# Optimization experiments

Measured on AMD Instinct MI355X. Metric: run time of the kernel, lower is better.

The kernel has to match this reference:

```python
"""One inference step of a 2-layer interleaved hybrid decoder: layer 0 = gated multi-scale retention (RetNet), layer 1 = gated Mamba-2 SSD mixer. Each layer: x + Mixer(RMSNorm(x)); final RMSNorm. Same weights serve a prompt group and a sample group.

Inputs:
  x_prompt   (BATCH, SEQ, D_MODEL)         positions 0..SEQ-1, fresh sequences (zero initial state)
  x_sample   (DEC_BATCH, DEC_SEQ, D_MODEL)  positions PAST_LEN..PAST_LEN+DEC_SEQ-1
  state_ret  (N_RET_LAYERS, DEC_BATCH, RET_HEADS, RET_DK, RET_DV)   retention recurrent state
  state_ssm  (N_SSM_LAYERS, DEC_BATCH, SSM_HEADS, SSM_DSTATE, SSM_HEADDIM)  SSD state (N x P per head)
  state_conv (N_SSM_LAYERS, DEC_BATCH, SSM_CONV-1, SSM_CONVDIM)  last (width-1) pre-conv x/B/C rows
  followed by the weights.
Output tuple (y_prompt, y_sample, ret_prompt, ret_sample, ssm_prompt, ssm_sample, conv_prompt, conv_sample):
  y_prompt    (BATCH, SEQ, D_MODEL)
  y_sample    (DEC_BATCH, DEC_SEQ, D_MODEL)
  ret_prompt  (N_RET_LAYERS, BATCH, RET_HEADS, RET_DK, RET_DV)
  ret_sample  (N_RET_LAYERS, DEC_BATCH, RET_HEADS, RET_DK, RET_DV)
  ssm_prompt  (N_SSM_LAYERS, BATCH, SSM_HEADS, SSM_DSTATE, SSM_HEADDIM)
  ssm_sample  (N_SSM_LAYERS, DEC_BATCH, SSM_HEADS, SSM_DSTATE, SSM_HEADDIM)
  conv_prompt (N_SSM_LAYERS, BATCH, SSM_CONV-1, SSM_CONVDIM)
  conv_sample (N_SSM_LAYERS, DEC_BATCH, SSM_CONV-1, SSM_CONVDIM)
"""
import math
import jax, jax.numpy as jnp
from jax import lax

D_MODEL = 1024
BATCH = 8
SEQ = 2048
DEPTH = 2
DEC_BATCH = 128
DEC_SEQ = 8
PAST_LEN = 16384

N_MIXERS = 2
N_RET_LAYERS = (DEPTH + 1) // 2
N_SSM_LAYERS = DEPTH // 2
RET_HEADS = 4
RET_DK = D_MODEL // RET_HEADS
RET_DV = 2 * RET_DK
RET_VW = RET_HEADS * RET_DV
RET_IN = 2 * RET_HEADS * RET_DK + 2 * RET_VW
SSM_DINNER = 2 * D_MODEL
SSM_HEADDIM = 64
SSM_HEADS = SSM_DINNER // SSM_HEADDIM
SSM_GROUPS = 8
SSM_DSTATE = 128
SSM_CONV = 4
SSM_CONVDIM = SSM_DINNER + 2 * SSM_GROUPS * SSM_DSTATE
SSM_IN = 2 * SSM_DINNER + 2 * SSM_GROUPS * SSM_DSTATE + SSM_HEADS
CHUNK = 128
ROPE_BASE = 10000.0
EPS = 1e-6


def _rms(x, axis=-1):
    xf = x.astype(jnp.float32)
    return xf * lax.rsqrt(jnp.mean(xf * xf, axis=axis, keepdims=True) + EPS)


def rmsnorm(x, g):
    return (_rms(x) * g.astype(jnp.float32)).astype(x.dtype)


def rope(x, pos):
    half = x.shape[-1] // 2
    freqs = ROPE_BASE ** (-jnp.arange(half, dtype=jnp.float32) / half)
    ang = pos.astype(jnp.float32)[:, None] * freqs[None, :]
    cos = jnp.cos(ang)[None, :, None, :]
    sin = jnp.sin(ang)[None, :, None, :]
    xf = x.astype(jnp.float32)
    x1, x2 = xf[..., :half], xf[..., half:]
    return jnp.concatenate([x1 * cos - x2 * sin, x1 * sin + x2 * cos], axis=-1).astype(x.dtype)


def chunked_linear_recurrence(q, k, v, log_a, s0):
    """Exact chunkwise form of S_t = a_t S_{t-1} + k_t^T v_t, o_t = q_t S_t.
    q, k (B, L, H, dk); v (B, L, H, dv); log_a (B, L, H); s0 (B, H, dk, dv)."""
    b, L, h, dk = q.shape
    dv = v.shape[-1]
    c = CHUNK if L % CHUNK == 0 else L
    n = L // c

    def to_chunks(t):
        return jnp.moveaxis(t.astype(jnp.float32).reshape((b, n, c) + t.shape[2:]), 1, 0)

    qs, ks, vs, las = to_chunks(q), to_chunks(k), to_chunks(v), to_chunks(log_a)
    mask = jnp.tril(jnp.ones((c, c), dtype=bool))

    def step(s, inp):
        qc, kc, vc, lac = inp
        cum = jnp.cumsum(lac, axis=1)
        cum_t = jnp.moveaxis(cum, 1, 2)
        diff = cum_t[..., :, None] - cum_t[..., None, :]
        decay = jnp.exp(jnp.where(mask, diff, -jnp.inf))
        scores = jnp.einsum('bihd,bjhd->bhij', qc, kc) * decay
        intra = jnp.einsum('bhij,bjhe->bihe', scores, vc)
        cross = jnp.einsum('bihd,bhde->bihe', qc, s) * jnp.exp(cum)[..., None]
        tail = jnp.exp(cum[:, -1:, :] - cum)
        s_new = jnp.exp(cum[:, -1, :])[..., None, None] * s + jnp.einsum('bjhd,bjh,bjhe->bhde', kc, tail, vc)
        return s_new, intra + cross

    s_fin, out = lax.scan(step, s0.astype(jnp.float32), (qs, ks, vs, las))
    out = jnp.moveaxis(out, 0, 1).reshape(b, L, h, dv)
    return out.astype(v.dtype), s_fin.astype(s0.dtype)


def retention_layer(h, s0, pos, w_in, head_norm, w_out):
    b, L, _ = h.shape
    proj = h @ w_in
    qk = RET_HEADS * RET_DK
    q = proj[..., :qk].reshape(b, L, RET_HEADS, RET_DK)
    k = proj[..., qk:2 * qk].reshape(b, L, RET_HEADS, RET_DK)
    v = proj[..., 2 * qk:2 * qk + RET_VW].reshape(b, L, RET_HEADS, RET_DV)
    gate = proj[..., 2 * qk + RET_VW:]
    q = rope(q, pos)
    k = rope(k, pos) * (RET_DK ** -0.5)
    log_gamma = jnp.log(1.0 - 2.0 ** (-5.0 - jnp.arange(RET_HEADS, dtype=jnp.float32)))
    log_a = jnp.broadcast_to(log_gamma, (b, L, RET_HEADS))
    o, s_new = chunked_linear_recurrence(q, k, v, log_a, s0)
    o = (_rms(o).reshape(b, L, RET_VW) * head_norm.astype(jnp.float32)).astype(h.dtype)
    return (o * jax.nn.silu(gate)) @ w_out, s_new


def trunk(x, ret_states, ssm_states, conv_states, pos, ret_norm, ret_w_in, ret_head_norm, ret_w_out,
          ssm_norm, ssm_w_in, ssm_conv_w, ssm_conv_b, ssm_dt_bias, ssm_a_log, ssm_d, ssm_gate_norm,
          ssm_w_out, final_norm):
    h = x
    ret_new, ssm_new, conv_new = [], [], []
    for i in range(DEPTH):
        j = i // N_MIXERS
        if i % N_MIXERS == 0:
            out, s = retention_layer(rmsnorm(h, ret_norm[j]), ret_states[j], pos,
                                     ret_w_in[j], ret_head_norm[j], ret_w_out[j])
            ret_new.append(s)
        else:
            out, s, cv = ssd_layer_full(rmsnorm(h, ssm_norm[j]), ssm_states[j], conv_states[j],
                                        ssm_w_in[j], ssm_conv_w[j], ssm_conv_b[j], ssm_dt_bias[j],
                                        ssm_a_log[j], ssm_d[j], ssm_gate_norm[j], ssm_w_out[j])
            ssm_new.append(s)
            conv_new.append(cv)
        h = h + out
    return rmsnorm(h, final_norm), jnp.stack(ret_new), jnp.stack(ssm_new), jnp.stack(conv_new)


def ssd_layer_full(h, s0, conv0, w_in, conv_w, conv_b, dt_bias, a_log, d_skip, gate_norm, w_out):
    b, L, _ = h.shape
    proj = h @ w_in
    z = proj[..., :SSM_DINNER]
    xbc = proj[..., SSM_DINNER:SSM_DINNER + SSM_CONVDIM]
    dt_raw = proj[..., SSM_DINNER + SSM_CONVDIM:]
    xpad = jnp.concatenate([conv0.astype(xbc.dtype), xbc], axis=1)
    conv = conv_b
    for w in range(SSM_CONV):
        conv = conv + xpad[:, w:w + L] * conv_w[w]
    xbc_c = jax.nn.silu(conv)
    new_conv = xpad[:, L:]
    gn = SSM_GROUPS * SSM_DSTATE
    rep = SSM_HEADS // SSM_GROUPS
    xs = xbc_c[..., :SSM_DINNER].reshape(b, L, SSM_HEADS, SSM_HEADDIM)
    bm = jnp.repeat(xbc_c[..., SSM_DINNER:SSM_DINNER + gn].reshape(b, L, SSM_GROUPS, SSM_DSTATE), rep, axis=2)
    cm = jnp.repeat(xbc_c[..., SSM_DINNER + gn:].reshape(b, L, SSM_GROUPS, SSM_DSTATE), rep, axis=2)
    dt = jax.nn.softplus(dt_raw.astype(jnp.float32) + dt_bias.astype(jnp.float32))
    log_a = dt * (-jnp.exp(a_log.astype(jnp.float32)))
    v = xs * dt[..., None].astype(xs.dtype)
    y, s_new = chunked_linear_recurrence(cm, bm, v, log_a, s0)
    y = (y + xs * d_skip[:, None]).reshape(b, L, SSM_DINNER)
    g = y * jax.nn.silu(z)
    g = _rms(g.reshape(b, L, SSM_GROUPS, SSM_DINNER // SSM_GROUPS)).reshape(b, L, SSM_DINNER)
    g = (g * gate_norm.astype(jnp.float32)).astype(h.dtype)
    return g @ w_out, s_new, new_conv


def setup_inputs(seed: int = 0) -> dict:
    key = jax.random.key(seed)
    ks = jax.random.split(key, 24)
    nr, ns = N_RET_LAYERS, N_SSM_LAYERS
    f32 = jnp.float32
    dt0 = jnp.exp(jax.random.uniform(ks[17], (ns, SSM_HEADS), f32) * (math.log(0.1) - math.log(0.001)) + math.log(0.001))
    return {
        "x_prompt": jax.random.normal(ks[0], (BATCH, SEQ, D_MODEL), f32),
        "x_sample": jax.random.normal(ks[1], (DEC_BATCH, DEC_SEQ, D_MODEL), f32),
        "state_ret": 0.1 * jax.random.normal(ks[2], (nr, DEC_BATCH, RET_HEADS, RET_DK, RET_DV), f32),
        "state_ssm": 0.1 * jax.random.normal(ks[3], (ns, DEC_BATCH, SSM_HEADS, SSM_DSTATE, SSM_HEADDIM), f32),
        "state_conv": jax.random.normal(ks[4], (ns, DEC_BATCH, SSM_CONV - 1, SSM_CONVDIM), f32),
        "ret_norm": 1.0 + 0.02 * jax.random.normal(ks[5], (nr, D_MODEL), f32),
        "ret_w_in": jax.random.normal(ks[6], (nr, D_MODEL, RET_IN), f32) * D_MODEL ** -0.5,
        "ret_head_norm": 1.0 + 0.02 * jax.random.normal(ks[7], (nr, RET_VW), f32),
        "ret_w_out": jax.random.normal(ks[8], (nr, RET_VW, D_MODEL), f32) * RET_VW ** -0.5,
        "ssm_norm": 1.0 + 0.02 * jax.random.normal(ks[9], (ns, D_MODEL), f32),
        "ssm_w_in": jax.random.normal(ks[10], (ns, D_MODEL, SSM_IN), f32) * D_MODEL ** -0.5,
        "ssm_conv_w": jax.random.normal(ks[11], (ns, SSM_CONV, SSM_CONVDIM), f32) * SSM_CONV ** -0.5,
        "ssm_conv_b": 0.01 * jax.random.normal(ks[12], (ns, SSM_CONVDIM), f32),
        "ssm_dt_bias": dt0 + jnp.log(-jnp.expm1(-dt0)),
        "ssm_a_log": jnp.log(jax.random.uniform(ks[13], (ns, SSM_HEADS), f32, 1.0, 16.0)),
        "ssm_d": 1.0 + 0.02 * jax.random.normal(ks[14], (ns, SSM_HEADS), f32),
        "ssm_gate_norm": 1.0 + 0.02 * jax.random.normal(ks[15], (ns, SSM_DINNER), f32),
        "ssm_w_out": jax.random.normal(ks[16], (ns, SSM_DINNER, D_MODEL), f32) * SSM_DINNER ** -0.5,
        "final_norm": 1.0 + 0.02 * jax.random.normal(ks[18], (D_MODEL,), f32),
    }


def reference(x_prompt, x_sample, state_ret, state_ssm, state_conv, ret_norm, ret_w_in, ret_head_norm,
              ret_w_out, ssm_norm, ssm_w_in, ssm_conv_w, ssm_conv_b, ssm_dt_bias, ssm_a_log, ssm_d,
              ssm_gate_norm, ssm_w_out, final_norm):
    weights = (ret_norm, ret_w_in, ret_head_norm, ret_w_out, ssm_norm, ssm_w_in, ssm_conv_w, ssm_conv_b,
               ssm_dt_bias, ssm_a_log, ssm_d, ssm_gate_norm, ssm_w_out, final_norm)
    bp = x_prompt.shape[0]
    dt = x_prompt.dtype
    ret0 = jnp.zeros((N_RET_LAYERS, bp, RET_HEADS, RET_DK, RET_DV), dt)
    ssm0 = jnp.zeros((N_SSM_LAYERS, bp, SSM_HEADS, SSM_DSTATE, SSM_HEADDIM), dt)
    conv0 = jnp.zeros((N_SSM_LAYERS, bp, SSM_CONV - 1, SSM_CONVDIM), dt)
    pos_p = jnp.arange(x_prompt.shape[1], dtype=jnp.int32)
    pos_s = PAST_LEN + jnp.arange(x_sample.shape[1], dtype=jnp.int32)
    y_prompt, ret_p, ssm_p, conv_p = trunk(x_prompt, ret0, ssm0, conv0, pos_p, *weights)
    y_sample, ret_s, ssm_s, conv_s = trunk(x_sample, state_ret, state_ssm, state_conv, pos_s, *weights)
    return (y_prompt, y_sample, ret_p, ret_s, ssm_p, ssm_s, conv_p, conv_s)
```

## Files before the change

kernel.hip:

```cpp
#include <hip/hip_runtime.h>
#include <hip/hip_cooperative_groups.h>
#include <stdint.h>
#include <stdio.h>
namespace cg = cooperative_groups;

typedef __attribute__((ext_vector_type(8))) short bf16x8;
typedef __attribute__((ext_vector_type(4))) short s16x4;
typedef __attribute__((ext_vector_type(4))) float f32x4;
typedef unsigned short u16;
typedef __attribute__((ext_vector_type(4))) unsigned int u32x4;
typedef __attribute__((ext_vector_type(2))) unsigned int u32x2;

#define NTHR 512
#define T_TOK 17408
#define NPROMPT 16384
#define LDS_BYTES 143360
#define PROJ_LD 6208

constexpr size_t OFF_WT0 = 0;
constexpr size_t OFF_WT1 = OFF_WT0 + (size_t)6144 * 1024 * 2;
constexpr size_t OFF_WT2 = OFF_WT1 + (size_t)1024 * 2048 * 2;
constexpr size_t OFF_WT3 = OFF_WT2 + (size_t)6272 * 1024 * 2;
constexpr size_t OFF_ROPE = OFF_WT3 + (size_t)1024 * 2048 * 2;
constexpr size_t OFF_H = OFF_ROPE + (size_t)2056 * 128 * 8;
// ... 7 lines not shown
constexpr size_t OFF_DT = OFF_DTRAW + (size_t)T_TOK * 32 * 4;
constexpr size_t OFF_CUM = OFF_DT + (size_t)T_TOK * 32 * 4;
constexpr size_t OFF_BAR = OFF_CUM + (size_t)T_TOK * 32 * 4;

constexpr size_t OUT_Y = 0;
constexpr size_t OUT_RETP = 17825792;
constexpr size_t OUT_RETS = 22020096;
constexpr size_t OUT_SSMP = 89128960;
constexpr size_t OUT_SSMS = 91226112;
constexpr size_t OUT_CONVP = 124780544;
constexpr size_t OUT_CONVS = 124878848;

struct Params {
  const float *x_prompt, *x_sample, *state_ret, *state_ssm, *state_conv, *ret_norm, *ret_w_in, *ret_head_norm,
      *ret_w_out, *ssm_norm, *ssm_w_in, *ssm_conv_w, *ssm_conv_b, *ssm_dt_bias, *ssm_a_log, *ssm_d, *ssm_gate_norm,
      *ssm_w_out, *final_norm;
  float* out;
  unsigned char* ws;
  long long phase_lo, phase_hi, dup, tidx, wv;
};

typedef __bf16 bf16x2_t __attribute__((ext_vector_type(2)));
typedef float f32x2_t __attribute__((ext_vector_type(2)));
__device__ __forceinline__ u16 f2bf(float f) {
  __bf16 r = (__bf16)f;
  return __builtin_bit_cast(u16, r);
}
__device__ __forceinline__ float bf2f(u16 h) { return __uint_as_float(((uint32_t)h) << 16); }
__device__ __forceinline__ uint32_t pack2(float a, float b) {
  f32x2_t v = {a, b};
  bf16x2_t r = __builtin_convertvector(v, bf16x2_t);
  return __builtin_bit_cast(uint32_t, r);
}
__device__ __forceinline__ float silu(float x) { return x * __builtin_amdgcn_rcpf(1.0f + __expf(-x)); }
__device__ __forceinline__ float row16_sum(float v) {
  v += __builtin_bit_cast(float, __builtin_amdgcn_update_dpp(0, __builtin_bit_cast(int, v), 0xB1, 0xF, 0xF, true));
  v += __builtin_bit_cast(float, __builtin_amdgcn_update_dpp(0, __builtin_bit_cast(int, v), 0x4E, 0xF, 0xF, true));
  v += __builtin_bit_cast(float, __builtin_amdgcn_update_dpp(0, __builtin_bit_cast(int, v), 0x124, 0xF, 0xF, true));
  v += __builtin_bit_cast(float, __builtin_amdgcn_update_dpp(0, __builtin_bit_cast(int, v), 0x128, 0xF, 0xF, true));
  return v;
}
__device__ __forceinline__ float wave_sum(float v) {
#pragma unroll
  for (int o = 32; o > 0; o >>= 1) v += __shfl_xor(v, o);
  return v;
}
__device__ __forceinline__ const float* xrow(const Params& p, int r) {
  return r < NPROMPT ? p.x_prompt + (size_t)r * 1024 : p.x_sample + (size_t)(r - NPROMPT) * 1024;
}
__device__ __forceinline__ s16x4 trread(const unsigned char* ptr) {
  return __builtin_amdgcn_ds_read_tr16_b64_v4i16((s16x4 __attribute__((address_space(3)))*)ptr);
}
__device__ __forceinline__ bf16x8 cat8(s16x4 a, s16x4 b) {
  bf16x8 r;
  r[0] = a[0]; r[1] = a[1]; r[2] = a[2]; r[3] = a[3];
  r[4] = b[0]; r[5] = b[1]; r[6] = b[2]; r[7] = b[3];
  return r;
}
__device__ __forceinline__ bf16x8 trfrag(const unsigned char* img, int rs, int kbase, int nbase, int lane) {
  const int g = lane >> 4, q = (lane & 15) >> 2, pp = lane & 3;
  const unsigned char* a = img + (kbase + 8 * g + q) * rs + (nbase + 4 * pp) * 2;
  s16x4 t0 = trread(a);
  s16x4 t1 = trread(a + 4 * rs);
  return cat8(t0, t1);
}

// ... 171 lines not shown
      unsigned char* base = smem;
#pragma unroll
      for (int i = 0; i < 4; ++i) *(u32x4*)(base + (srow + 64 * i) * LR + skc * 16) = ra[0][i];
#pragma unroll
      for (int i = 0; i < 2; ++i) *(u32x4*)(base + BM * LR + (srow + 64 * i) * LR + skc * 16) = rb[0][i];
    }
    __syncthreads();

    f32x4 acc[4][4];
    f32x4 accT[4][4];
#pragma unroll
    for (int i = 0; i < 4; ++i)
#pragma unroll
      for (int j = 0; j < 4; ++j) {
        acc[i][j] = (f32x4){0.f, 0.f, 0.f, 0.f};
        accT[i][j] = (f32x4){0.f, 0.f, 0.f, 0.f};
      }

    for (int kt2 = 0; kt2 < KT; kt2 += 2) {
#pragma unroll
     for (int par = 0; par < 2; ++par) {
      const int kt = kt2 + par;
      if (kt + 2 < KT) {
#pragma unroll
        for (int i = 0; i < 4; ++i) ra[par][i] = *(const u32x4*)(ap + (size_t)(64 * i) * K + (kt + 2) * BK);
#pragma unroll
        for (int i = 0; i < 2; ++i) rb[par][i] = *(const u32x4*)(bp + (size_t)(64 * i) * K + (kt + 2) * BK);
      }
      const unsigned char* abase = smem + par * BUFB + (wm * 64 + l15) * LR + g * 16;
      const unsigned char* bbase = smem + par * BUFB + BM * LR + (wn * 64 + l15) * LR + g * 16;
      if (!skip_mma)
#pragma unroll
      for (int ks = 0; ks < 2; ++ks) {
        bf16x8 af[4], bfr[4];
#pragma unroll
        for (int mf = 0; mf < 4; ++mf) af[mf] = *(const bf16x8*)(abase + mf * 16 * LR + ks * 64);
#pragma unroll
        for (int nf = 0; nf < 4; ++nf) bfr[nf] = *(const bf16x8*)(bbase + nf * 16 * LR + ks * 64);
#pragma unroll
        for (int mf = 0; mf < 4; ++mf)
#pragma unroll
          for (int nf = 0; nf < 4; ++nf)
            acc[mf][nf] = __builtin_amdgcn_mfma_f32_16x16x32_bf16(af[mf], bfr[nf], acc[mf][nf], 0, 0, 0);
      }
      if (NH > 0) {
        const int per = KT / NH;
        if (((kt + 1) % per) == 0) {
          const int h = (kt + 1) / per - 1;
#pragma unroll
          for (int mf = 0; mf < 4; ++mf)
#pragma unroll
            for (int r = 0; r < 4; ++r) {
              float s = rstdS[(wm * 64 + mf * 16 + 4 * g + r) * NH + h];
#pragma unroll
              for (int nf = 0; nf < 4; ++nf) {
                accT[mf][nf][r] += s * acc[mf][nf][r];
                acc[mf][nf][r] = 0.f;
              }
            }
        }
      }
      if (kt + 1 < KT) {
        unsigned char* base = smem + (par ^ 1) * BUFB;
#pragma unroll
        for (int i = 0; i < 4; ++i) *(u32x4*)(base + (srow + 64 * i) * LR + skc * 16) = ra[par ^ 1][i];
#pragma unroll
        for (int i = 0; i < 2; ++i) *(u32x4*)(base + BM * LR + (srow + 64 * i) * LR + skc * 16) = rb[par ^ 1][i];
      }
      __syncthreads();
     }
    }

#pragma unroll
    for (int mf = 0; mf < 4; ++mf) {
      __builtin_amdgcn_sched_barrier(0);
      float rvv[4][4];
// ... 328 lines not shown
#undef BAR
#undef SCHED
}

__device__ __forceinline__ void unpack8(const u32x4 u, float* xv) {
  xv[0] = bf2f((u16)(u.x & 0xffff)); xv[1] = bf2f((u16)(u.x >> 16));
  xv[2] = bf2f((u16)(u.y & 0xffff)); xv[3] = bf2f((u16)(u.y >> 16));
  xv[4] = bf2f((u16)(u.z & 0xffff)); xv[5] = bf2f((u16)(u.z >> 16));
  xv[6] = bf2f((u16)(u.w & 0xffff)); xv[7] = bf2f((u16)(u.w >> 16));
}

__device__ void phase_conv(const Params& p, unsigned char* smem, const int rep) {
  const int tid = (int)p.tidx;
  const float* dtraw = (const float*)(p.ws + OFF_DTRAW);
  float* dtv = (float*)(p.ws + OFF_DT);
  float* cumv = (float*)(p.ws + OFF_CUM);
  {
    float* laS = (float*)smem;
    const int tok = tid >> 3, h0 = (tid & 7) * 4;
    const float4 bias = *(const float4*)(p.ssm_dt_bias + h0);
    const float4 al = *(const float4*)(p.ssm_a_log + h0);
    const float4 an = make_float4(-expf(al.x), -expf(al.y), -expf(al.z), -expf(al.w));
    for (int sc = blockIdx.x; sc < 384; sc += gridDim.x) {
      int row0, len;
      if (sc < 256) { row0 = sc * 64; len = 64; } else { row0 = NPROMPT + (sc - 256) * 8; len = 8; }
      if (tok < len) {
        const float4 x = *(const float4*)(dtraw + (size_t)(row0 + tok) * 32 + h0);
        float4 dt;
        { float v = x.x + bias.x; dt.x = v > 20.f ? v : log1pf(expf(v)); }
        { float v = x.y + bias.y; dt.y = v > 20.f ? v : log1pf(expf(v)); }
        { float v = x.z + bias.z; dt.z = v > 20.f ? v : log1pf(expf(v)); }
        { float v = x.w + bias.w; dt.w = v > 20.f ? v : log1pf(expf(v)); }
        *(float4*)(dtv + (size_t)(row0 + tok) * 32 + h0) = dt;
        *(float4*)(laS + tok * 32 + h0) = make_float4(dt.x * an.x, dt.y * an.y, dt.z * an.z, dt.w * an.w);
      }
      __syncthreads();
      if (tok < len) {
        float4 c = make_float4(0.f, 0.f, 0.f, 0.f);
        for (int t = 0; t <= tok; ++t) {
          const float4 v = *(const float4*)(laS + t * 32 + h0);
          c.x += v.x; c.y += v.y; c.z += v.z; c.w += v.w;
        }
        *(float4*)(cumv + (size_t)(row0 + tok) * 32 + h0) = c;
      }
      __syncthreads();
    }
  }
  const u16* proj = (const u16*)(p.ws + OFF_PROJ);
  u16* xbcc = (u16*)(p.ws + OFF_XBCC);
  const int gtid = blockIdx.x * NTHR + tid;
  const int ch0 = (gtid & 511) * 8, rb = gtid >> 9;
  float wgt[4][8], bs[8];
#pragma unroll
  for (int wv = 0; wv < 4; ++wv) {
    const float4 w0 = *(const float4*)(p.ssm_conv_w + (size_t)wv * 4096 + ch0);
    const float4 w1 = *(const float4*)(p.ssm_conv_w + (size_t)wv * 4096 + ch0 + 4);
    wgt[wv][0] = w0.x; wgt[wv][1] = w0.y; wgt[wv][2] = w0.z; wgt[wv][3] = w0.w;
    wgt[wv][4] = w1.x; wgt[wv][5] = w1.y; wgt[wv][6] = w1.z; wgt[wv][7] = w1.w;
  }
  {
    const float4 b0 = *(const float4*)(p.ssm_conv_b + ch0), b1 = *(const float4*)(p.ssm_conv_b + ch0 + 4);
    bs[0] = b0.x; bs[1] = b0.y; bs[2] = b0.z; bs[3] = b0.w; bs[4] = b1.x; bs[5] = b1.y; bs[6] = b1.z; bs[7] = b1.w;
  }
  const int rows_per = T_TOK / (int)(gridDim.x * NTHR / 512);
  for (int rr = 0; rr < rep; ++rr) {
    float hm3[8], hm2[8], hm1[8];
    const int rbeg = rb * rows_per;
// ... 29 lines not shown
            }
#pragma unroll
            for (int q = 0; q < 8; ++q) {
              if (k == 1) hm1[q] = hv[q];
              if (k == 2) hm2[q] = hv[q];
              if (k == 3) hm3[q] = hv[q];
            }
          }
        }
        float xc[8], o[8];
        unpack8(cur[q4], xc);
#pragma unroll
        for (int q = 0; q < 8; ++q) {
          const float a = bs[q] + hm3[q] * wgt[0][q] + hm2[q] * wgt[1][q] + hm1[q] * wgt[2][q] + xc[q] * wgt[3][q];
          o[q] = silu(a);
          hm3[q] = hm2[q]; hm2[q] = hm1[q]; hm1[q] = xc[q];
        }
        u32x4 ov;
        ov.x = pack2(o[0], o[1]); ov.y = pack2(o[2], o[3]); ov.z = pack2(o[4], o[5]); ov.w = pack2(o[6], o[7]);
        *(u32x4*)(xbcc + (size_t)row * 4096 + ch0) = ov;
      }
#pragma unroll
      for (int q = 0; q < 4; ++q) cur[q] = nxt[q];
    }
  }
}

template <int DK, int MODE>
__device__ void rec_prompt_item(const Params& p, const int item, unsigned char* smem) {
  constexpr int QS = (DK + 16) * 2;
  constexpr int VS = 160, PS = 144;
  constexpr int MF = DK / 128;
  constexpr int KS = DK / 32;
  constexpr int NQ = DK / 64;
  constexpr int CPR = DK / 8;
  unsigned char* Qs = smem;
  unsigned char* Ks = Qs + 64 * QS;
  unsigned char* STs = Ks + 64 * QS;
  unsigned char* Vs = STs + 64 * QS;
  unsigned char* Vts = Vs + 64 * VS;
  unsigned char* Ps = Vts + 64 * VS;
  float* cumS = (float*)(Ps + 64 * PS);
  float* uS = cumS + 64;

  const int tid = (int)p.tidx, lane = tid & 63, w = tid >> 6;
  const int l15 = lane & 15, g = lane >> 4;
  const int b = item >> 5;
  const int h = (MODE == 0) ? ((item >> 3) & 3) : (item & 31);
  const int s = (MODE == 0) ? (item & 7) : 0;
  const int row0 = b * 2048;

  const u16* src;
  int sstride, qcol, kcol, vcol;
  if (MODE == 0) {
    src = (const u16*)(p.ws + OFF_PROJ); sstride = PROJ_LD;
    qcol = h * 256; kcol = 1024 + h * 256; vcol = 2048 + h * 512 + s * 64;
  } else {
    src = (const u16*)(p.ws + OFF_XBCC); sstride = 4096;
    qcol = 3072 + (h >> 2) * 128; kcol = 2048 + (h >> 2) * 128; vcol = h * 64;
  }
  const float* dtv = (const float*)(p.ws + OFF_DT);
  const float* cumv = (const float*)(p.ws + OFF_CUM);
  const float lg = (MODE == 0) ? logf(1.0f - exp2f(-5.0f - (float)h)) : 0.f;

  const int vrow = tid >> 3, vkc = tid & 7;
  const int jt = tid & 63;

  constexpr int NSET = (MODE == 1) ? 2 : 1;
  u32x4 rq[2][NQ], rk[2][NQ], rv[2];
  float pcj[2] = {0.f, 0.f}, puj[2] = {1.f, 1.f}, pclast[2] = {0.f, 0.f}, pct[2] = {0.f, 0.f}, put[2] = {1.f, 1.f};
  u16 gz[2][2][4];
  const u16* gsrc = (const u16*)(p.ws + OFF_PROJ);
  const int gcol = (MODE == 0) ? (4096 + h * 512 + s * 64) : (h * 64);
  const int fi = w >> 1, fe0 = 2 * (w & 1);
  const int fis = (int)p.wv >> 1, fe0s = 2 * ((int)p.wv & 1);
  const int dw = w * (DK / 8);

#define PF_ISSUE(SET, RBASE)                                                                       \
  {                                                                                                \
    const int rb_ = (RBASE);                                                                       \
    _Pragma("unroll") for (int i = 0; i < NQ; ++i) {                                               \
      int c_ = tid + NTHR * i, rr_ = c_ / CPR, kc_ = c_ % CPR;                                     \
      rq[SET][i] = *(const u32x4*)(src + (size_t)(rb_ + rr_) * sstride + qcol + kc_ * 8);          \
      rk[SET][i] = *(const u32x4*)(src + (size_t)(rb_ + rr_) * sstride + kcol + kc_ * 8);          \
    }                                                                                              \
    rv[SET] = *(const u32x4*)(src + (size_t)(rb_ + vrow) * sstride + vcol + vkc * 8);              \
    if (MODE == 1) {                                                                               \
      pcj[SET] = cumv[(size_t)(rb_ + vrow) * 32 + h]; puj[SET] = dtv[(size_t)(rb_ + vrow) * 32 + h]; \
      pclast[SET] = cumv[(size_t)(rb_ + 63) * 32 + h];                                             \
      pct[SET] = cumv[(size_t)(rb_ + jt) * 32 + h]; put[SET] = dtv[(size_t)(rb_ + jt) * 32 + h];   \
    }                                                                                              \
    _Pragma("unroll") for (int x = 0; x < 2; ++x)                                                  \
      _Pragma("unroll") for (int r = 0; r < 4; ++r)                                                \
        gz[SET][x][r] = gsrc[(size_t)(rb_ + 16 * fi + 4 * g + r) * PROJ_LD + gcol + 16 * (fe0 + x) + l15]; \
  }

  f32x4 S[MF][4];
#pragma unroll
  for (int i = 0; i < MF; ++i)
#pragma unroll
    for (int j = 0; j < 4; ++j) S[i][j] = (f32x4){0.f, 0.f, 0.f, 0.f};

  float gnv[2];
  const float dsk = (MODE == 1) ? p.ssm_d[h] : 0.f;
#pragma unroll
  for (int x = 0; x < 2; ++x) {
    const int e = 16 * (fe0 + x) + l15;
    gnv[x] = (MODE == 0) ? p.ret_head_norm[h * 512 + s * 64 + e] : p.ssm_gate_norm[h * 64 + e];
  }

  PF_ISSUE(0, row0)
  if (NSET == 2) PF_ISSUE(1, row0 + 64)

  for (int c2 = 0; c2 < 32; c2 += 2) {
#pragma unroll
   for (int par2 = 0; par2 < 2; ++par2) {
    const int par = par2 & (NSET - 1);
    const int c = c2 + par2;
    const int r0 = row0 + c * 64;
#pragma unroll
    for (int i = 0; i < NQ; ++i) {
      int cc = tid + NTHR * i, rr = cc / CPR, kc = cc % CPR;
      *(u32x4*)(Qs + rr * QS + kc * 16) = rq[par][i];
      *(u32x4*)(Ks + rr * QS + kc * 16) = rk[par][i];
    }
    {
      const u32x4 rvv = rv[par];
      *(u32x4*)(Vs + vrow * VS + vkc * 16) = rvv;
      float cj, uj, cl;
      if (MODE == 0) { cj = (float)(vrow + 1) * lg; uj = 1.f; cl = 64.f * lg; } else { cj = pcj[par]; uj = puj[par]; cl = pclast[par]; }
      const float wj = uj * __expf(cl - cj);
      u32x4 o;
      o.x = pack2(bf2f((u16)(rvv.x & 0xffff)) * wj, bf2f((u16)(rvv.x >> 16)) * wj);
      o.y = pack2(bf2f((u16)(rvv.y & 0xffff)) * wj, bf2f((u16)(rvv.y >> 16)) * wj);
      o.z = pack2(bf2f((u16)(rvv.z & 0xffff)) * wj, bf2f((u16)(rvv.z >> 16)) * wj);
      o.w = pack2(bf2f((u16)(rvv.w & 0xffff)) * wj, bf2f((u16)(rvv.w >> 16)) * wj);
      *(u32x4*)(Vts + vrow * VS + vkc * 16) = o;
    }
    if (tid < 64) {
      if (MODE == 0) { cumS[tid] = (float)(tid + 1) * lg; uS[tid] = 1.f; } else { cumS[tid] = pct[par]; uS[tid] = put[par]; }
    }
#pragma unroll
    for (int mf = 0; mf < MF; ++mf)
#pragma unroll
      for (int nf = 0; nf < 4; ++nf) {
        u32x2 o;
        o.x = pack2(S[mf][nf][0], S[mf][nf][1]);
        o.y = pack2(S[mf][nf][2], S[mf][nf][3]);
        *(u32x2*)(STs + (16 * nf + l15) * QS + (dw + 16 * mf + 4 * g) * 2) = o;
      }
    u16 gzc[2][4];
#pragma unroll
    for (int x = 0; x < 2; ++x)
#pragma unroll
      for (int r = 0; r < 4; ++r) gzc[x][r] = gz[par][x][r];
    __syncthreads();
    if (c + NSET < 32) PF_ISSUE(par, r0 + 64 * NSET)
    f32x4 sc[2], cr[2];
#pragma unroll
    for (int x = 0; x < 2; ++x) { sc[x] = (f32x4){0.f, 0.f, 0.f, 0.f}; cr[x] = (f32x4){0.f, 0.f, 0.f, 0.f}; }
#pragma unroll 4
    for (int ks = 0; ks < KS; ++ks) {
      const bf16x8 a = *(const bf16x8*)(Qs + (16 * fi + l15) * QS + ks * 64 + g * 16);
      bf16x8 bk[2], bs[2];
#pragma unroll
      for (int x = 0; x < 2; ++x) {
        bk[x] = *(const bf16x8*)(Ks + (16 * (fe0 + x) + l15) * QS + ks * 64 + g * 16);
        bs[x] = *(const bf16x8*)(STs + (16 * (fe0 + x) + l15) * QS + ks * 64 + g * 16);
      }
#pragma unroll
      for (int x = 0; x < 2; ++x) {
        sc[x] = __builtin_amdgcn_mfma_f32_16x16x32_bf16(a, bk[x], sc[x], 0, 0, 0);
        cr[x] = __builtin_amdgcn_mfma_f32_16x16x32_bf16(a, bs[x], cr[x], 0, 0, 0);
      }
    }
    float ci[4];
#pragma unroll
    for (int r = 0; r < 4; ++r) ci[r] = cumS[16 * fi + 4 * g + r];
#pragma unroll
    for (int x = 0; x < 2; ++x) {
      const int fj = fe0 + x;
      const int j = 16 * fj + l15;
      const float cj = cumS[j], uj = uS[j];
#pragma unroll
      for (int r = 0; r < 4; ++r) {
        const int i = 16 * fi + 4 * g + r;
        float v = 0.f;
        if (j <= i) v = sc[x][r] * __expf(ci[r] - cj) * uj;
        *(u16*)(Ps + i * PS + j * 2) = f2bf(v);
      }
    }
    {
      const float atot = __expf(cumS[63]);
#pragma unroll
      for (int mf = 0; mf < MF; ++mf)
#pragma unroll
        for (int nf = 0; nf < 4; ++nf)
#pragma unroll
          for (int r = 0; r < 4; ++r) S[mf][nf][r] *= atot;
#pragma unroll
      for (int ks = 0; ks < 2; ++ks) {
        bf16x8 af[MF], bfv[4];
#pragma unroll
        for (int mf = 0; mf < MF; ++mf) af[mf] = trfrag(Ks, QS, 32 * ks, dw + 16 * mf, lane);
#pragma unroll
        for (int nf = 0; nf < 4; ++nf) bfv[nf] = trfrag(Vts, VS, 32 * ks, 16 * nf, lane);
#pragma unroll
        for (int mf = 0; mf < MF; ++mf)
#pragma unroll
          for (int nf = 0; nf < 4; ++nf)
            S[mf][nf] = __builtin_amdgcn_mfma_f32_16x16x32_bf16(af[mf], bfv[nf], S[mf][nf], 0, 0, 0);
      }
    }
    __syncthreads();
    f32x4 in[2];
#pragma unroll
    for (int x = 0; x < 2; ++x) in[x] = (f32x4){0.f, 0.f, 0.f, 0.f};
#pragma unroll
    for (int ks = 0; ks < 2; ++ks) {
      const bf16x8 a = *(const bf16x8*)(Ps + (16 * fi + l15) * PS + ks * 64 + g * 16);
      bf16x8 bv[2];
#pragma unroll
      for (int x = 0; x < 2; ++x) bv[x] = trfrag(Vs, VS, 32 * ks, 16 * (fe0 + x), lane);
#pragma unroll
      for (int x = 0; x < 2; ++x) in[x] = __builtin_amdgcn_mfma_f32_16x16x32_bf16(a, bv[x], in[x], 0, 0, 0);
    }
    {
      float ss[4] = {0.f, 0.f, 0.f, 0.f};
      u16* aout = (u16*)(p.ws + OFF_A2);
      float* parts = (float*)(p.ws + OFF_PARTS);
#pragma unroll
      for (int x = 0; x < 2; ++x) {
        const int e = 16 * (fe0 + x) + l15;
        const float gn = gnv[x];
        const int ocol = (MODE == 0) ? (h * 512 + s * 64 + e) : (h * 64 + e);
#pragma unroll
        for (int r = 0; r < 4; ++r) {
          const int i = 16 * fi + 4 * g + r;
          float o = in[x][r] + cr[x][r] * __expf(ci[r]);
          const float gv = bf2f(gzc[x][r]);
          float val;
          if (MODE == 0) {
            ss[r] += o * o;
            val = o * gn * silu(gv);
          } else {
            const float xs = bf2f(*(const u16*)(Vs + i * VS + e * 2));
            const float y = o + xs * dsk;
            const float gg = y * silu(gv);
            ss[r] += gg * gg;
            val = gg * gn;
          }
          aout[(size_t)(r0 + i) * 2048 + ocol] = f2bf(val);
        }
      }
#pragma unroll
      for (int r = 0; r < 4; ++r) {
        const float v = row16_sum(ss[r]);
        if (l15 == 0) {
          const int i = 16 * fi + 4 * g + r;
          const int slot = (MODE == 0) ? (h * 16 + s * 2 + (w & 1)) : ((h >> 2) * 8 + (h & 3) * 2 + (w & 1));
          parts[(size_t)(r0 + i) * 64 + slot] = v;
        }
      }
    }
    __syncthreads();
   }
  }
#undef PF_ISSUE
  {
    float* so;
    int pitch;
    if (MODE == 0) { so = p.out + OUT_RETP + ((size_t)(b * 4 + h) * 256) * 512 + s * 64; pitch = 512; }
    else { so = p.out + OUT_SSMP + ((size_t)(b * 32 + h) * 128) * 64; pitch = 64; }
#pragma unroll
    for (int mf = 0; mf < MF; ++mf)
#pragma unroll
      for (int nf = 0; nf < 4; ++nf)
#pragma unroll
        for (int r = 0; r < 4; ++r)
          so[(size_t)(dw + 16 * mf + 4 * g + r) * pitch + 16 * nf + l15] = S[mf][nf][r];
  }
}

#define SAMPLE_DECODE(ITEM, B_, H_, S_)                              \
  const int B_ = (ITEM) >> 5;                                        \
// ... 47 lines not shown
  const u16* gsrc = (const u16*)(p.ws + OFF_PROJ) + vz;
  const float* dtv = (const float*)(p.ws + OFF_DT) + vz;
  const float* cumv = (const float*)(p.ws + OFF_CUM) + vz;
  u16* aout = (u16*)(p.ws + OFF_A2);
  float* parts = (float*)(p.ws + OFF_PARTS);

  u32x4 rqk[2] = {(u32x4){0u, 0u, 0u, 0u}, (u32x4){0u, 0u, 0u, 0u}}, rv[2] = {(u32x4){0u, 0u, 0u, 0u}, (u32x4){0u, 0u, 0u, 0u}};
  f32x4 sv[2][NB][4];
  u16 gzs[2] = {0, 0};
  float pcu[2] = {0.f, 0.f}, pvc[2] = {0.f, 0.f}, pvu[2] = {1.f, 1.f}, pvl[2] = {0.f, 0.f};
  const int nitems = 4096 * rep;
  const int G = (int)gridDim.x;
  if ((int)blockIdx.x < nitems) SAMPLE_ISSUE(0, ((int)blockIdx.x & 4095) + vz)
  for (int itb = blockIdx.x; itb < nitems; itb += 2 * G) {
#pragma unroll
   for (int par = 0; par < 2; ++par) {
    const int item0 = itb + par * G;
    if (item0 < nitems) {
    if (item0 + G < nitems) SAMPLE_ISSUE(par ^ 1, ((item0 + G) & 4095) + vz)
    __builtin_amdgcn_sched_barrier(0);
    const int item = (item0 & 4095) + vz;
    SAMPLE_DECODE(item, b, h, s)
    const int row0 = NPROMPT + b * 8;
    const u16 gzv = gzs[par];
    const u32x4 rqkc = rqk[par], rvc = rv[par];
    float* qS = (float*)smem + par * SET_FLOATS;
    float* kS = qS + 8 * DK;
    float* vS = kS + 8 * DK;
    float* scS = vS + 512;
    float* redS = scS + 64;
    float* cuS = redS + 4096;
    u16* kTb = (u16*)(cuS + 64);
    u16* vwTb = kTb + DK * 8;
    const float lgh = (MODE == 0) ? logf(1.0f - exp2f(-5.0f - (float)h)) : 0.f;
    if (tid < 2 * DK) {
      const int which = tid / DK, c = tid % DK;
      float* dst = (which ? kS : qS) + (c / CPR) * DK + (c % CPR) * 8;
      dst[0] = bf2f((u16)(rqkc.x & 0xffff)); dst[1] = bf2f((u16)(rqkc.x >> 16));
      dst[2] = bf2f((u16)(rqkc.y & 0xffff)); dst[3] = bf2f((u16)(rqkc.y >> 16));
      dst[4] = bf2f((u16)(rqkc.z & 0xffff)); dst[5] = bf2f((u16)(rqkc.z >> 16));
      dst[6] = bf2f((u16)(rqkc.w & 0xffff)); dst[7] = bf2f((u16)(rqkc.w >> 16));
      if (which) {
        u16* dT = kTb + ((c % CPR) * 8) * 8 + (c / CPR);
        dT[0 * 8] = (u16)(rqkc.x & 0xffff); dT[1 * 8] = (u16)(rqkc.x >> 16);
        dT[2 * 8] = (u16)(rqkc.y & 0xffff); dT[3 * 8] = (u16)(rqkc.y >> 16);
        dT[4 * 8] = (u16)(rqkc.z & 0xffff); dT[5 * 8] = (u16)(rqkc.z >> 16);
        dT[6 * 8] = (u16)(rqkc.w & 0xffff); dT[7 * 8] = (u16)(rqkc.w >> 16);
      }
    }
    if (tid < 64) {
      const int t = tid >> 3, kc = tid & 7;
      float vv[8];
      vv[0] = bf2f((u16)(rvc.x & 0xffff)); vv[1] = bf2f((u16)(rvc.x >> 16));
      vv[2] = bf2f((u16)(rvc.y & 0xffff)); vv[3] = bf2f((u16)(rvc.y >> 16));
      vv[4] = bf2f((u16)(rvc.z & 0xffff)); vv[5] = bf2f((u16)(rvc.z >> 16));
      vv[6] = bf2f((u16)(rvc.w & 0xffff)); vv[7] = bf2f((u16)(rvc.w >> 16));
      float* dst = vS + t * 64 + kc * 8;
      const float wt = (MODE == 0) ? __expf((float)(7 - t) * lgh) : pvu[par] * __expf(pvl[par] - pvc[par]);
      u16* dT = vwTb + (kc * 8) * 8 + t;
#pragma unroll
      for (int x = 0; x < 8; ++x) { dst[x] = vv[x]; dT[x * 8] = f2bf(vv[x] * wt); }
    }
    if (MODE == 1 && tid < 16) cuS[tid] = pcu[par];
    __syncthreads();
    float cum[8], u[8];
    if (MODE == 0) {
#pragma unroll
      for (int t = 0; t < 8; ++t) { cum[t] = (float)(t + 1) * lgh; u[t] = 1.f; }
    } else {
#pragma unroll
      for (int t = 0; t < 8; ++t) { cum[t] = cuS[t]; u[t] = cuS[8 + t]; }
    }
    if (w == 0) {
      f32x4 sacc = (f32x4){0.f, 0.f, 0.f, 0.f};
#pragma unroll
      for (int ks = 0; ks < DK / 32; ++ks) {
        const float* qp = qS + (l15 & 7) * DK + ks * 32 + 8 * g;
        const float* kp = kS + (l15 & 7) * DK + ks * 32 + 8 * g;
        const float4 a0 = *(const float4*)qp, a1 = *(const float4*)(qp + 4);
        const float4 b0 = *(const float4*)kp, b1 = *(const float4*)(kp + 4);
        u32x4 qa_, kb_;
        qa_.x = pack2(a0.x, a0.y); qa_.y = pack2(a0.z, a0.w); qa_.z = pack2(a1.x, a1.y); qa_.w = pack2(a1.z, a1.w);
        kb_.x = pack2(b0.x, b0.y); kb_.y = pack2(b0.z, b0.w); kb_.z = pack2(b1.x, b1.y); kb_.w = pack2(b1.z, b1.w);
        sacc = __builtin_amdgcn_mfma_f32_16x16x32_bf16(__builtin_bit_cast(bf16x8, qa_), __builtin_bit_cast(bf16x8, kb_), sacc, 0, 0, 0);
      }
      if (g < 2 && l15 < 8) {
        float cj = 0.f, uj = 0.f;
#pragma unroll
        for (int t = 0; t < 8; ++t) if (t == l15) { cj = cum[t]; uj = u[t]; }
#pragma unroll
        for (int r = 0; r < 4; ++r) {
          const int i = 4 * g + r;
          float ci = 0.f;
#pragma unroll
          for (int t = 0; t < 8; ++t) if (t == i) ci = cum[t];
          scS[i * 8 + l15] = (l15 <= i) ? sacc[r] * __expf(ci - cj) * uj : 0.f;
        }
      }
    }
    {
      float* s1 = (MODE == 0) ? p.out + OUT_RETS + ((size_t)(b * 4 + h) * 256) * 512 + s * 64
                              : p.out + OUT_SSMS + ((size_t)(b * 32 + h) * 128) * 64;
      const float atot = __expf(cum[7]);
      const bf16x8 zero8 = (bf16x8){0, 0, 0, 0, 0, 0, 0, 0};
      bf16x8 kA[NB], vB[4], qa;
#pragma unroll
      for (int db = 0; db < NB; ++db) {
        const bf16x8 t8 = *(const bf16x8*)(kTb + (dbase + 16 * db + l15) * 8);
        kA[db] = (g == 0) ? t8 : zero8;
      }
#pragma unroll
      for (int eb = 0; eb < 4; ++eb) {
        const bf16x8 t8 = *(const bf16x8*)(vwTb + (16 * eb + l15) * 8);
        vB[eb] = (g == 0) ? t8 : zero8;
      }
      {
        const float* qrow = qS + (l15 & 7) * DK + dbase + 4 * g;
        const float4 q0 = *(const float4*)qrow;
        float4 q1 = make_float4(0.f, 0.f, 0.f, 0.f);
        if (NB == 2) q1 = *(const float4*)(qrow + 16);
        u32x4 qq;
        qq.x = pack2(q0.x, q0.y); qq.y = pack2(q0.z, q0.w); qq.z = pack2(q1.x, q1.y); qq.w = pack2(q1.z, q1.w);
        if (l15 >= 8) qq = (u32x4){0u, 0u, 0u, 0u};
        qa = __builtin_bit_cast(bf16x8, qq);
      }
#pragma unroll
      for (int eb = 0; eb < 4; ++eb) {
        u32x4 sb;
        sb.x = pack2(sv[par][0][eb][0], sv[par][0][eb][1]);
        sb.y = pack2(sv[par][0][eb][2], sv[par][0][eb][3]);
        if (NB == 2) {
          sb.z = pack2(sv[par][NB - 1][eb][0], sv[par][NB - 1][eb][1]);
          sb.w = pack2(sv[par][NB - 1][eb][2], sv[par][NB - 1][eb][3]);
        } else { sb.z = 0u; sb.w = 0u; }
        const f32x4 o3 = __builtin_amdgcn_mfma_f32_16x16x32_bf16(qa, __builtin_bit_cast(bf16x8, sb),
                                                                 (f32x4){0.f, 0.f, 0.f, 0.f}, 0, 0, 0);
        if (g < 2) {
#pragma unroll
          for (int r = 0; r < 4; ++r) redS[(w * 8 + 4 * g + r) * 64 + 16 * eb + l15] = o3[r];
        }
#pragma unroll
        for (int db = 0; db < NB; ++db) {
          f32x4 c = sv[par][db][eb];
          c[0] *= atot; c[1] *= atot; c[2] *= atot; c[3] *= atot;
          const f32x4 dn = __builtin_amdgcn_mfma_f32_16x16x32_bf16(kA[db], vB[eb], c, 0, 0, 0);
#pragma unroll
          for (int r = 0; r < 4; ++r) s1[(size_t)(dbase + 16 * db + 4 * g + r) * pitch + 16 * eb + l15] = dn[r];
        }
      }
    }
    __syncthreads();
    {
      const int i = w, e = lane;
      float o = 0.f;
#pragma unroll
      for (int ww = 0; ww < 8; ++ww) o += redS[(ww * 8 + i) * 64 + e];
      float ci = 0.f;
#pragma unroll
      for (int t = 0; t < 8; ++t) if (t == i) ci = cum[t];
      o *= __expf(ci);
#pragma unroll
      for (int jj = 0; jj < 8; ++jj) if (jj <= i) o += scS[i * 8 + jj] * vS[jj * 64 + e];
      const int row = row0 + i;
      const float gv = bf2f(gzv);
      if (MODE == 0) {
        const float ssq = wave_sum(o * o);
        const float val = o * p.ret_head_norm[h * 512 + s * 64 + e] * silu(gv);
        aout[(size_t)row * 2048 + h * 512 + s * 64 + e] = f2bf(val);
        if (lane < 2) parts[(size_t)row * 64 + h * 16 + s * 2 + lane] = lane == 0 ? ssq : 0.f;
      } else {
        const float y = o + vS[i * 64 + e] * p.ssm_d[h];
        const float gg = y * silu(gv);
        const float ssq = wave_sum(gg * gg);
        aout[(size_t)row * 2048 + h * 64 + e] = f2bf(gg * p.ssm_gate_norm[h * 64 + e]);
        if (lane < 2) parts[(size_t)row * 64 + (h >> 2) * 8 + (h & 3) * 2 + lane] = lane == 0 ? ssq : 0.f;
      }
    }
    }
   }
  }
  __syncthreads();
}

template <int DK, int MODE>
__device__ void phase_rec(const Params& p, unsigned char* smem, const int rep_p, const int rep_s) {
  for (int item = blockIdx.x; item < 256 * rep_p; item += gridDim.x) rec_prompt_item<DK, MODE>(p, item & 255, smem);
  rec_sample_loop<DK, MODE>(p, smem, rep_s);
}

#ifndef PHASE_MASK
#define PHASE_MASK 0x3ff
#endif
#ifndef DUP_MASK
// ... 188 lines not shown
```

Measured before the change: 1.393 ms.

## Use base-2 exponent decays, precompute prefetch offsets, and split GEMM B-fragment loads

Cumulative log-decays are now kept in base-2 by scaling by log2(e) and using log2f, so every decay exponential becomes a raw exp2 instruction with no extra multiply. The prompt recurrent kernel precomputes per-thread byte offsets for its Q/K/V/gate prefetch loads and output stores, which removes repeated index arithmetic from the inner loop. The GEMM inner loop loads B fragments in two halves to cut live registers, and the inner k-loop unroll factor now depends on MODE. These changes lower ALU and register pressure but leave the memory traffic unchanged.

Result: no change. 1.374 ms (-1.4%).

```diff
diff --git a/kernel.hip b/kernel.hip
--- a/kernel.hip
+++ b/kernel.hip
@@ -63,6 +63,7 @@
   bf16x2_t r = __builtin_convertvector(v, bf16x2_t);
   return __builtin_bit_cast(uint32_t, r);
 }
+__device__ __forceinline__ float ex2(float x) { return __builtin_amdgcn_exp2f(x); }
 __device__ __forceinline__ float silu(float x) { return x * __builtin_amdgcn_rcpf(1.0f + __expf(-x)); }
 __device__ __forceinline__ float row16_sum(float v) {
   v += __builtin_bit_cast(float, __builtin_amdgcn_update_dpp(0, __builtin_bit_cast(int, v), 0xB1, 0xF, 0xF, true));
@@ -300,16 +301,19 @@
       if (!skip_mma)
 #pragma unroll
       for (int ks = 0; ks < 2; ++ks) {
-        bf16x8 af[4], bfr[4];
+        bf16x8 af[4], bfr[2];
 #pragma unroll
         for (int mf = 0; mf < 4; ++mf) af[mf] = *(const bf16x8*)(abase + mf * 16 * LR + ks * 64);
 #pragma unroll
-        for (int nf = 0; nf < 4; ++nf) bfr[nf] = *(const bf16x8*)(bbase + nf * 16 * LR + ks * 64);
-#pragma unroll
-        for (int mf = 0; mf < 4; ++mf)
-#pragma unroll
-          for (int nf = 0; nf < 4; ++nf)
-            acc[mf][nf] = __builtin_amdgcn_mfma_f32_16x16x32_bf16(af[mf], bfr[nf], acc[mf][nf], 0, 0, 0);
+        for (int nh = 0; nh < 2; ++nh) {
+#pragma unroll
+          for (int n2 = 0; n2 < 2; ++n2) bfr[n2] = *(const bf16x8*)(bbase + (nh * 2 + n2) * 16 * LR + ks * 64);
+#pragma unroll
+          for (int mf = 0; mf < 4; ++mf)
+#pragma unroll
+            for (int n2 = 0; n2 < 2; ++n2)
+              acc[mf][nh * 2 + n2] = __builtin_amdgcn_mfma_f32_16x16x32_bf16(af[mf], bfr[n2], acc[mf][nh * 2 + n2], 0, 0, 0);
+        }
       }
       if (NH > 0) {
         const int per = KT / NH;
@@ -704,7 +708,8 @@
         { float v = x.z + bias.z; dt.z = v > 20.f ? v : log1pf(expf(v)); }
         { float v = x.w + bias.w; dt.w = v > 20.f ? v : log1pf(expf(v)); }
         *(float4*)(dtv + (size_t)(row0 + tok) * 32 + h0) = dt;
-        *(float4*)(laS + tok * 32 + h0) = make_float4(dt.x * an.x, dt.y * an.y, dt.z * an.z, dt.w * an.w);
+        *(float4*)(laS + tok * 32 + h0) = make_float4(dt.x * an.x * 1.4426950408889634f, dt.y * an.y * 1.4426950408889634f,
+                                                      dt.z * an.z * 1.4426950408889634f, dt.w * an.w * 1.4426950408889634f);
       }
       __syncthreads();
       if (tok < len) {
@@ -800,6 +805,7 @@
   constexpr int VS = 160, PS = 144;
   constexpr int MF = DK / 128;
   constexpr int KS = DK / 32;
+  constexpr int KUNR = (MODE == 1) ? 2 : 4;
   constexpr int NQ = DK / 64;
   constexpr int CPR = DK / 8;
   unsigned char* Qs = smem;
@@ -829,7 +835,7 @@
   }
   const float* dtv = (const float*)(p.ws + OFF_DT);
   const float* cumv = (const float*)(p.ws + OFF_CUM);
-  const float lg = (MODE == 0) ? logf(1.0f - exp2f(-5.0f - (float)h)) : 0.f;
+  const float lg = (MODE == 0) ? log2f(1.0f - exp2f(-5.0f - (float)h)) : 0.f;
 
   const int vrow = tid >> 3, vkc = tid & 7;
   const int jt = tid & 63;
@@ -844,23 +850,50 @@
   const int fis = (int)p.wv >> 1, fe0s = 2 * ((int)p.wv & 1);
   const int dw = w * (DK / 8);
 
+  unsigned qoff[NQ], goff[4], aoff[4];
+#pragma unroll
+  for (int i = 0; i < NQ; ++i) {
+    const int c_ = tid + NTHR * i;
+    qoff[i] = (unsigned)(((c_ / CPR) * sstride + qcol + (c_ % CPR) * 8) * 2);
+  }
+  const unsigned voffv = (unsigned)((vrow * sstride + vcol + vkc * 8) * 2);
+#pragma unroll
+  for (int r = 0; r < 4; ++r) {
+    goff[r] = (unsigned)(((16 * fi + 4 * g + r) * PROJ_LD + gcol + 16 * fe0 + l15) * 2);
+    aoff[r] = (unsigned)(((16 * fi + 4 * g + r) * 2048 + ((MODE == 0) ? (h * 512 + s * 64) : (h * 64)) + 16 * fe0 + l15) * 2);
+  }
+  const int kdelta = (kcol - qcol) * 2;
+
 #define PF_ISSUE(SET, RBASE)                                                                       \
   {                                                                                                \
     const int rb_ = (RBASE);                                                                       \
-    _Pragma("unroll") for (int i = 0; i < NQ; ++i) {                                               \
-      int c_ = tid + NTHR * i, rr_ = c_ / CPR, kc_ = c_ % CPR;                                     \
-      rq[SET][i] = *(const u32x4*)(src + (size_t)(rb_ + rr_) * sstride + qcol + kc_ * 8);          \
-      rk[SET][i] = *(const u32x4*)(src + (size_t)(rb_ + rr_) * sstride + kcol + kc_ * 8);          \
+    if (true) {                                                                                    \
+      const char* sb_ = (const char*)src + (size_t)rb_ * (size_t)(sstride * 2);                    \
+      const char* gb_ = (const char*)gsrc + (size_t)rb_ * (size_t)(PROJ_LD * 2);                   \
+      _Pragma("unroll") for (int i = 0; i < NQ; ++i) {                                             \
+        rq[SET][i] = *(const u32x4*)(sb_ + qoff[i]);                                               \
+        rk[SET][i] = *(const u32x4*)(sb_ + kdelta + qoff[i]);                                      \
+      }                                                                                            \
+      rv[SET] = *(const u32x4*)(sb_ + voffv);                                                      \
+      if (MODE == 1) {                                                                             \
+        pcj[SET] = cumv[(size_t)(rb_ + vrow) * 32 + h]; puj[SET] = dtv[(size_t)(rb_ + vrow) * 32 + h]; \
+        pclast[SET] = cumv[(size_t)(rb_ + 63) * 32 + h];                                           \
+        pct[SET] = cumv[(size_t)(rb_ + jt) * 32 + h]; put[SET] = dtv[(size_t)(rb_ + jt) * 32 + h]; \
+      }                                                                                            \
+      _Pragma("unroll") for (int x = 0; x < 2; ++x)                                                \
+        _Pragma("unroll") for (int r = 0; r < 4; ++r)                                              \
+          gz[SET][x][r] = *(const u16*)(gb_ + 32 * x + goff[r]);                                   \
+    } else {                                                                                       \
+      _Pragma("unroll") for (int i = 0; i < NQ; ++i) {                                             \
+        int c_ = tid + NTHR * i, rr_ = c_ / CPR, kc_ = c_ % CPR;                                   \
+        rq[SET][i] = *(const u32x4*)(src + (size_t)(rb_ + rr_) * sstride + qcol + kc_ * 8);        \
+        rk[SET][i] = *(const u32x4*)(src + (size_t)(rb_ + rr_) * sstride + kcol + kc_ * 8);        \
+      }                                                                                            \
+      rv[SET] = *(const u32x4*)(src + (size_t)(rb_ + vrow) * sstride + vcol + vkc * 8);            \
+      _Pragma("unroll") for (int x = 0; x < 2; ++x)                                                \
+        _Pragma("unroll") for (int r = 0; r < 4; ++r)                                              \
+          gz[SET][x][r] = gsrc[(size_t)(rb_ + 16 * fi + 4 * g + r) * PROJ_LD + gcol + 16 * (fe0 + x) + l15]; \
     }                                                                                              \
-    rv[SET] = *(const u32x4*)(src + (size_t)(rb_ + vrow) * sstride + vcol + vkc * 8);              \
-    if (MODE == 1) {                                                                               \
-      pcj[SET] = cumv[(size_t)(rb_ + vrow) * 32 + h]; puj[SET] = dtv[(size_t)(rb_ + vrow) * 32 + h]; \
-      pclast[SET] = cumv[(size_t)(rb_ + 63) * 32 + h];                                             \
-      pct[SET] = cumv[(size_t)(rb_ + jt) * 32 + h]; put[SET] = dtv[(size_t)(rb_ + jt) * 32 + h];   \
-    }                                                                                              \
-    _Pragma("unroll") for (int x = 0; x < 2; ++x)                                                  \
-      _Pragma("unroll") for (int r = 0; r < 4; ++r)                                                \
-        gz[SET][x][r] = gsrc[(size_t)(rb_ + 16 * fi + 4 * g + r) * PROJ_LD + gcol + 16 * (fe0 + x) + l15]; \
   }
 
   f32x4 S[MF][4];
@@ -897,7 +930,7 @@
       *(u32x4*)(Vs + vrow * VS + vkc * 16) = rvv;
       float cj, uj, cl;
       if (MODE == 0) { cj = (float)(vrow + 1) * lg; uj = 1.f; cl = 64.f * lg; } else { cj = pcj[par]; uj = puj[par]; cl = pclast[par]; }
-      const float wj = uj * __expf(cl - cj);
+      const float wj = uj * ex2(cl - cj);
       u32x4 o;
       o.x = pack2(bf2f((u16)(rvv.x & 0xffff)) * wj, bf2f((u16)(rvv.x >> 16)) * wj);
       o.y = pack2(bf2f((u16)(rvv.y & 0xffff)) * wj, bf2f((u16)(rvv.y >> 16)) * wj);
@@ -927,7 +960,7 @@
     f32x4 sc[2], cr[2];
 #pragma unroll
     for (int x = 0; x < 2; ++x) { sc[x] = (f32x4){0.f, 0.f, 0.f, 0.f}; cr[x] = (f32x4){0.f, 0.f, 0.f, 0.f}; }
-#pragma unroll 4
+#pragma unroll KUNR
     for (int ks = 0; ks < KS; ++ks) {
       const bf16x8 a = *(const bf16x8*)(Qs + (16 * fi + l15) * QS + ks * 64 + g * 16);
       bf16x8 bk[2], bs[2];
@@ -954,12 +987,12 @@
       for (int r = 0; r < 4; ++r) {
         const int i = 16 * fi + 4 * g + r;
         float v = 0.f;
-        if (j <= i) v = sc[x][r] * __expf(ci[r] - cj) * uj;
+        if (j <= i) v = sc[x][r] * ex2(ci[r] - cj) * uj;
         *(u16*)(Ps + i * PS + j * 2) = f2bf(v);
       }
     }
     {
-      const float atot = __expf(cumS[63]);
+      const float atot = ex2(cumS[63]);
 #pragma unroll
       for (int mf = 0; mf < MF; ++mf)
 #pragma unroll
@@ -1005,7 +1038,7 @@
 #pragma unroll
         for (int r = 0; r < 4; ++r) {
           const int i = 16 * fi + 4 * g + r;
-          float o = in[x][r] + cr[x][r] * __expf(ci[r]);
+          float o = in[x][r] + cr[x][r] * ex2(ci[r]);
           const float gv = bf2f(gzc[x][r]);
           float val;
           if (MODE == 0) {
@@ -1018,7 +1051,7 @@
             ss[r] += gg * gg;
             val = gg * gn;
           }
-          aout[(size_t)(r0 + i) * 2048 + ocol] = f2bf(val);
+          *(u16*)((char*)aout + (size_t)r0 * 4096 + 32 * x + aoff[r]) = f2bf(val);
         }
       }
 #pragma unroll
@@ -1132,7 +1165,7 @@
     float* cuS = redS + 4096;
     u16* kTb = (u16*)(cuS + 64);
     u16* vwTb = kTb + DK * 8;
-    const float lgh = (MODE == 0) ? logf(1.0f - exp2f(-5.0f - (float)h)) : 0.f;
+    const float lgh = (MODE == 0) ? log2f(1.0f - exp2f(-5.0f - (float)h)) : 0.f;
     if (tid < 2 * DK) {
       const int which = tid / DK, c = tid % DK;
       float* dst = (which ? kS : qS) + (c / CPR) * DK + (c % CPR) * 8;
@@ -1156,7 +1189,7 @@
       vv[4] = bf2f((u16)(rvc.z & 0xffff)); vv[5] = bf2f((u16)(rvc.z >> 16));
       vv[6] = bf2f((u16)(rvc.w & 0xffff)); vv[7] = bf2f((u16)(rvc.w >> 16));
       float* dst = vS + t * 64 + kc * 8;
-      const float wt = (MODE == 0) ? __expf((float)(7 - t) * lgh) : pvu[par] * __expf(pvl[par] - pvc[par]);
+      const float wt = (MODE == 0) ? ex2((float)(7 - t) * lgh) : pvu[par] * ex2(pvl[par] - pvc[par]);
       u16* dT = vwTb + (kc * 8) * 8 + t;
 #pragma unroll
       for (int x = 0; x < 8; ++x) { dst[x] = vv[x]; dT[x * 8] = f2bf(vv[x] * wt); }
@@ -1194,14 +1227,14 @@
           float ci = 0.f;
 #pragma unroll
           for (int t = 0; t < 8; ++t) if (t == i) ci = cum[t];
-          scS[i * 8 + l15] = (l15 <= i) ? sacc[r] * __expf(ci - cj) * uj : 0.f;
+          scS[i * 8 + l15] = (l15 <= i) ? sacc[r] * ex2(ci - cj) * uj : 0.f;
         }
       }
     }
     {
       float* s1 = (MODE == 0) ? p.out + OUT_RETS + ((size_t)(b * 4 + h) * 256) * 512 + s * 64
                               : p.out + OUT_SSMS + ((size_t)(b * 32 + h) * 128) * 64;
-      const float atot = __expf(cum[7]);
+      const float atot = ex2(cum[7]);
       const bf16x8 zero8 = (bf16x8){0, 0, 0, 0, 0, 0, 0, 0};
       bf16x8 kA[NB], vB[4], qa;
 #pragma unroll
@@ -1258,7 +1291,7 @@
       float ci = 0.f;
 #pragma unroll
       for (int t = 0; t < 8; ++t) if (t == i) ci = cum[t];
-      o *= __expf(ci);
+      o *= ex2(ci);
 #pragma unroll
       for (int jj = 0; jj < 8; ++jj) if (jj <= i) o += scS[i * 8 + jj] * vS[jj * 64 + e];
       const int row = row0 + i;
```
